# Kernel tuning notes

Hardware: AMD Instinct MI355X
Metric: run time of the kernel (lower is better)

The kernel has to match this reference:

```python
"""Hybrid decoder layer (Hymba-style parallel head groups).

Per layer i (pre-RMSNorm everywhere, plain residual adds):
  h = h + 1/2 * SwiGLU_1(RMSNorm(h))                       macaron half-step FFN
  u = RMSNorm(h); z = u @ W_in (one combined projection, columns partitioned)
    mLSTM group : 4 heads, causal depthwise conv + SiLU on q/k, exponential input gate,
                  sigmoid forget gate, stabilised matrix memory in chunkwise-parallel form,
                  per-head RMSNorm, sigmoid output gate
    FoX group   : 8 heads, softmax attention with logit[t,s] += sum_{s<j<=t} log f_j,
                  swept in 128-query blocks over the causal key prefix, per-head RMSNorm
  h = h + concat(mLSTM heads, FoX heads) @ W_out
  h = h + 1/2 * SwiGLU_2(RMSNorm(h))                       macaron half-step FFN
  h = h + sigmoid(RMSNorm(h) @ W_g) * RMSNorm(p[i] @ W_p)  gated per-layer embedding
out = RMSNorm(h)

Inputs:  x (BATCH, SEQ, D_MODEL) f32, p (DEPTH, BATCH, SEQ, D_PLE) f32, per-layer weights
         stacked on a leading DEPTH axis.
Output:  (BATCH, SEQ, D_MODEL).
"""
import jax, jax.numpy as jnp
from jax import lax
import numpy as np

D_MODEL = 1024
BATCH = 8
SEQ = 4096
DEPTH = 1

D_PLE = 256
D_FF = 2816
NH_M = 4
DV_M = D_MODEL // 8
DK_M = DV_M // 2
CHUNK_M = 64
CONV_W = 4
NH_F = 8
DH_F = D_MODEL // 16
Q_BLOCK = 128
D_MIX = NH_M * DV_M + NH_F * DH_F
IN_SIZES = (2 * NH_M * DK_M, NH_M * DV_M, NH_M * DV_M, 2 * NH_M,
            NH_F * DH_F, NH_F * DH_F, NH_F * DH_F, NH_F)
N_IN = sum(IN_SIZES)
EPS = 1e-6
MLSTM_F_BIAS = 3.0
FOX_F_BIAS = 2.0


def rmsnorm(x, g):
    xf = x.astype(jnp.float32)
    y = xf * lax.rsqrt(jnp.mean(xf * xf, axis=-1, keepdims=True) + EPS)
    return (y * g.astype(jnp.float32)).astype(x.dtype)


def swiglu(x, w_gate, w_up, w_down):
    return (jax.nn.silu(x @ w_gate) * (x @ w_up)) @ w_down


def causal_depthwise_conv(x, w):
    return lax.conv_general_dilated(
        x, w[:, None, :].astype(x.dtype), window_strides=(1,),
        padding=[(w.shape[0] - 1, 0)], dimension_numbers=("NWC", "WIO", "NWC"),
        feature_group_count=x.shape[-1])


def head_rmsnorm(t, g):
    B, S, NH, DH = t.shape
    return rmsnorm(t, g.reshape(NH, DH)).reshape(B, S, NH * DH)


def mlstm_chunkwise(q, k, v, i_pre, f_pre):
    """Stabilised mLSTM, chunkwise-parallel. q,k (B,NH,S,DK), v (B,NH,S,DV), i_pre,f_pre (B,NH,S), f32.
    Recurrent meaning: C_t = f_t C_{t-1} + i_t k_t v_t^T, n_t = f_t n_{t-1} + i_t k_t,
    h_t = (q_t C_t) / max(|q_t . n_t|, 1), i_t = exp(i_pre), f_t = sigmoid(f_pre).
    """
    B, NH, S, DK = q.shape
    DV = v.shape[-1]
    L = CHUNK_M
    NC = S // L
    q = q.reshape(B, NH, NC, L, DK) * DK ** -0.5
    k = k.reshape(B, NH, NC, L, DK)
    v = v.reshape(B, NH, NC, L, DV)
    log_i = i_pre.reshape(B, NH, NC, L)
    log_f = jax.nn.log_sigmoid(f_pre).reshape(B, NH, NC, L)
    b = jnp.cumsum(log_f, axis=-1)
    g = b[..., -1]
    a = g[..., None] - b + log_i

    def step(carry, xs):
        C, n, m = carry
        k_c, v_c, a_c, g_c = xs
        m_new = jnp.maximum(g_c + m, jnp.max(a_c, axis=-1))
        decay = jnp.exp(g_c + m - m_new)
        w = jnp.exp(a_c - m_new[..., None])
        C_new = decay[..., None, None] * C + jnp.einsum("bhl,bhld,bhle->bhde", w, k_c, v_c)
        n_new = decay[..., None] * n + jnp.einsum("bhl,bhld->bhd", w, k_c)
        return (C_new, n_new, m_new), (C, n, m)

    init = (jnp.zeros((B, NH, DK, DV), jnp.float32), jnp.zeros((B, NH, DK), jnp.float32),
            jnp.zeros((B, NH), jnp.float32))
    xs = (jnp.moveaxis(k, 2, 0), jnp.moveaxis(v, 2, 0), jnp.moveaxis(a, 2, 0), jnp.moveaxis(g, 2, 0))
    _, (C_prev, n_prev, m_prev) = lax.scan(step, init, xs)
    C_prev = jnp.moveaxis(C_prev, 0, 2)
    n_prev = jnp.moveaxis(n_prev, 0, 2)
    m_prev = jnp.moveaxis(m_prev, 0, 2)

    inter = b + m_prev[..., None]
    causal = jnp.tril(jnp.ones((L, L), dtype=bool))
    D = jnp.where(causal, b[..., :, None] - b[..., None, :] + log_i[..., None, :], -jnp.inf)
    m_t = jnp.maximum(inter, jnp.max(D, axis=-1))
    w_inter = jnp.exp(inter - m_t)
    P = jnp.exp(D - m_t[..., None]) * jnp.einsum("bhcld,bhcsd->bhcls", q, k)
    num = (w_inter[..., None] * jnp.einsum("bhcld,bhcde->bhcle", q, C_prev)
           + jnp.einsum("bhcls,bhcse->bhcle", P, v))
    den = w_inter * jnp.einsum("bhcld,bhcd->bhcl", q, n_prev) + jnp.sum(P, axis=-1)
    h = num / jnp.maximum(jnp.abs(den), jnp.exp(-m_t))[..., None]
    return h.reshape(B, NH, S, DV)


def forgetting_attention(q, k, v, f_pre):
    """FoX: q,k,v (B,H,S,DH), f_pre (B,H,S). logit[t,s] = q_t.k_s/sqrt(d) + c_t - c_s, c = cumsum log f."""
    S = q.shape[2]
    scale = q.shape[-1] ** -0.5
    c = jnp.cumsum(jax.nn.log_sigmoid(f_pre.astype(jnp.float32)), axis=-1)
    outs = []
    for blk in range(S // Q_BLOCK):
        q0, q1 = blk * Q_BLOCK, (blk + 1) * Q_BLOCK
        logits = jnp.einsum("bhqd,bhkd->bhqk", q[:, :, q0:q1], k[:, :, :q1]).astype(jnp.float32) * scale
        logits = logits + c[:, :, q0:q1, None] - c[:, :, None, :q1]
        mask = (q0 + jnp.arange(Q_BLOCK))[:, None] >= jnp.arange(q1)[None, :]
        probs = jax.nn.softmax(jnp.where(mask, logits, -jnp.inf), axis=-1).astype(v.dtype)
        outs.append(jnp.einsum("bhqk,bhkd->bhqd", probs, v[:, :, :q1]))
    return jnp.concatenate(outs, axis=2)


def setup_inputs(seed: int = 0) -> dict:
    key = jax.random.key(seed)
    ks = jax.random.split(key, 24)
    f32 = jnp.float32

    def nrm(k, shape, fan_in):
        return jax.random.normal(k, shape, f32) * fan_in ** -0.5

    def gain(k, n):
        return 1.0 + 0.02 * jax.random.normal(k, (DEPTH, n), f32)

    b_gates = jnp.concatenate(
        [0.1 * jax.random.normal(ks[9], (DEPTH, NH_M), f32),
         MLSTM_F_BIAS + 0.1 * jax.random.normal(ks[10], (DEPTH, NH_M), f32)], axis=-1)
    return {
        "x": jax.random.normal(ks[0], (BATCH, SEQ, D_MODEL), f32),
        "p": jax.random.normal(ks[1], (DEPTH, BATCH, SEQ, D_PLE), f32),
        "ffn1_norm": gain(ks[2], D_MODEL),
        "ffn1_w_gate": nrm(ks[3], (DEPTH, D_MODEL, D_FF), D_MODEL),
        "ffn1_w_up": nrm(ks[4], (DEPTH, D_MODEL, D_FF), D_MODEL),
        "ffn1_w_down": nrm(ks[5], (DEPTH, D_FF, D_MODEL), D_FF),
        "mix_norm": gain(ks[6], D_MODEL),
        "w_in": nrm(ks[7], (DEPTH, D_MODEL, N_IN), D_MODEL),
        "conv_qk": nrm(ks[8], (DEPTH, CONV_W, 2 * NH_M * DK_M), CONV_W),
        "b_mlstm_gates": b_gates,
        "b_fox_f": FOX_F_BIAS + 0.1 * jax.random.normal(ks[11], (DEPTH, NH_F), f32),
        "mlstm_out_norm": gain(ks[12], NH_M * DV_M),
        "fox_out_norm": gain(ks[13], NH_F * DH_F),
        "w_out": nrm(ks[14], (DEPTH, D_MIX, D_MODEL), D_MIX),
        "ffn2_norm": gain(ks[15], D_MODEL),
        "ffn2_w_gate": nrm(ks[16], (DEPTH, D_MODEL, D_FF), D_MODEL),
        "ffn2_w_up": nrm(ks[17], (DEPTH, D_MODEL, D_FF), D_MODEL),
        "ffn2_w_down": nrm(ks[18], (DEPTH, D_FF, D_MODEL), D_FF),
        "ple_gate_norm": gain(ks[19], D_MODEL),
        "w_ple_gate": nrm(ks[20], (DEPTH, D_MODEL, D_MODEL), D_MODEL),
        "w_ple_proj": nrm(ks[21], (DEPTH, D_PLE, D_MODEL), D_PLE),
        "ple_proj_norm": gain(ks[22], D_MODEL),
        "final_norm": 1.0 + 0.02 * jax.random.normal(ks[23], (D_MODEL,), f32),
    }


def reference(x, p, ffn1_norm, ffn1_w_gate, ffn1_w_up, ffn1_w_down, mix_norm, w_in, conv_qk,
              b_mlstm_gates, b_fox_f, mlstm_out_norm, fox_out_norm, w_out, ffn2_norm,
              ffn2_w_gate, ffn2_w_up, ffn2_w_down, ple_gate_norm, w_ple_gate, w_ple_proj,
              ple_proj_norm, final_norm):
    B, S, _ = x.shape
    split_idx = [int(s) for s in np.cumsum(IN_SIZES)[:-1]]

    def heads(t, nh):
        return t.reshape(B, S, nh, -1).transpose(0, 2, 1, 3)

    h = x
    for i in range(DEPTH):
        h = h + 0.5 * swiglu(rmsnorm(h, ffn1_norm[i]), ffn1_w_gate[i], ffn1_w_up[i], ffn1_w_down[i])

        u = rmsnorm(h, mix_norm[i])
        z = u @ w_in[i]
        m_qk, m_v, m_o, m_if, f_q, f_k, f_v, f_f = jnp.split(z, split_idx, axis=-1)

        m_qk = jax.nn.silu(causal_depthwise_conv(m_qk, conv_qk[i]))
        m_q, m_k = jnp.split(m_qk, 2, axis=-1)
        gates = (m_if.astype(jnp.float32) + b_mlstm_gates[i].astype(jnp.float32)).transpose(0, 2, 1)
        h_m = mlstm_chunkwise(heads(m_q, NH_M).astype(jnp.float32), heads(m_k, NH_M).astype(jnp.float32),
                              heads(m_v, NH_M).astype(jnp.float32), gates[:, :NH_M], gates[:, NH_M:])
        h_m = h_m.astype(u.dtype).transpose(0, 2, 1, 3)
        y_m = head_rmsnorm(h_m, mlstm_out_norm[i]) * jax.nn.sigmoid(m_o)

        f_gate = (f_f + b_fox_f[i]).transpose(0, 2, 1)
        h_f = forgetting_attention(heads(f_q, NH_F), heads(f_k, NH_F), heads(f_v, NH_F), f_gate)
        y_f = head_rmsnorm(h_f.transpose(0, 2, 1, 3), fox_out_norm[i])

        h = h + jnp.concatenate([y_m, y_f], axis=-1) @ w_out[i]

        h = h + 0.5 * swiglu(rmsnorm(h, ffn2_norm[i]), ffn2_w_gate[i], ffn2_w_up[i], ffn2_w_down[i])

        gate = jax.nn.sigmoid(rmsnorm(h, ple_gate_norm[i]) @ w_ple_gate[i])
        h = h + gate * rmsnorm(p[i] @ w_ple_proj[i], ple_proj_norm[i])

    return rmsnorm(h, final_norm)
```

## Files before the change

kernel.hip:

```cpp
#include <hip/hip_runtime.h>
#include <hip/hip_cooperative_groups.h>
#include <hip/hip_bf16.h>
#include <cstdio>
#include <cstdint>
#include <cmath>
namespace cg = cooperative_groups;
namespace pg8 {
#define PG8_LAS __attribute__((address_space(3)))
typedef unsigned short bf16_t;
typedef short bf16x8 __attribute__((ext_vector_type(8)));
typedef float f32x4 __attribute__((ext_vector_type(4)));
typedef unsigned u32x4 __attribute__((ext_vector_type(4)));
constexpr int BM = 256, BK = 64, HALF = 128, HTB = HALF * BK * 2  , STAGE_BYTES = 8 * HTB, NXCD = 8, WGM = 8;

__host__ __device__ __forceinline__ int lds_byte(int r, int c) { const int st = (r >> 4) * 2 + (c >> 5), rr = r & 15, cc = c & 31, ob = rr * 64 + cc * 2; return st * 1024 + (ob ^ (((ob >> 9) & 1) << 5)); }
__host__ __device__ __forceinline__ void stage_rc(int b, int& R, int& C) { const int st = b / 1024, sb = b % 1024, swz = sb ^ (((sb >> 9) & 1) << 5); R = (st >> 1) * 16 + swz / 64; C = (st & 1) * 32 + (swz % 64) / 2; }
__host__ __device__ __forceinline__ int perm32(int rho) { const int n = rho >> 4, i = rho & 15; return 8 * (i >> 2) + 4 * n + (i & 3); }

struct Unit { int pm, pn; };
struct Gemm { const bf16_t* A; const bf16_t* Bt; int M, N, K; };

struct StaticOrder {
    int nM, nN, nwg, G, c;
    __host__ __device__ void init(int M, int N, int G_, int c_) { nM = M / BM; nN = N / BM; nwg = nM * nN; G = G_; c = c_; }
// ... 331 lines not shown
  const bf16*Kh=K+rowbase*DM+h*D,*Vh=V+rowbase*DM+h*D;
  const unsigned lds0=(unsigned)(uintptr_t)shm;
  float*wsf=(float*)(shm+LDS_WS)+wid*64;
  const bf16*ksrc=Kh+(long)lane*DM+wid*8;
  const bf16*vsrc=Vh+(long)(16*(wid&3)+(lane>>2))*DM+(wid>>2)*32+(lane&3)*8;
  const unsigned kdst=lds0+LDS_K+wid*1024, vdst=lds0+LDS_V+wid*1024;
  #define DMA_K(t,slot) glds16(ksrc+(long)(t)*KVBLK*DM,(unsigned)__builtin_amdgcn_readfirstlane(kdst+(slot)))
  #define DMA_V(t,slot) glds16(vsrc+(long)(t)*KVBLK*DM,(unsigned)__builtin_amdgcn_readfirstlane(vdst+(slot)))
  const int vb0=(int)(lds0+LDS_V)+((lane>>4)&1)*32+(lane&3)*8+(4*hi+((lane&15)>>2))*64;
  const char*Kbase=shm+LDS_K; bf16x8 kf[8];
  const lds_cptr shm3=(lds_cptr)shm; const lds_cptr kp0=shm3+LDS_K+hi*1024+r32*16; const lds_cptr vp0=shm3+LDS_V+((lane>>4)&1)*32+(lane&3)*8+(4*hi+((lane&15)>>2))*64;
  const int NT=(q0+QB)/KVBLK;
  DMA_K(0,0);DMA_V(0,0);DMA_K(1,SLOTB);
  bf16x8 qr[4];
  #pragma unroll
  for(int d0=0;d0<4;++d0)qr[d0]=*reinterpret_cast<const bf16x8*>(&Qw[(long)r32*DM+d0*16+hi*8]);
  float l_reg=0.f;f32x16 o[2];o[0]=f32x16{};o[1]=f32x16{};
  const int qrel=wid*QBLK+r32;
  float aq=cl[q0+qrel];
  #define CINIT(C0,C1,t) do{ const lds_f4ptr cp_=(lds_f4ptr)(cl+64*(t)+4*hi); _Pragma("unroll") for(int j_=0;j_<4;++j_){ const f32x4_t v0_=cp_[2*j_],v1_=cp_[8+2*j_]; _Pragma("unroll") for(int i_=0;i_<4;++i_){ C0[4*j_+i_]=aq-v0_[i_]; C1[4*j_+i_]=aq-v1_[i_]; } } }while(0)
  #define CMASK(P0,P1,t) do{int jb_=(t)-(NT-4); if(jb_>=0)cmask(P0,P1,jb_,qrel,hi);}while(0)
  bool resc=false;
  #define START(P0,P1) do{ const float rm=rowmax(P0,P1); resc=false; \
    { const float dl=rm; aq=fsub_s(aq,dl); \
      _Pragma("unroll") for(int r=0;r<16;++r){P0[r]=fsub_s(P0[r],dl);P1[r]=fsub_s(P1[r],dl);} } \
    _Pragma("unroll") for(int r=0;r<16;++r)P0[r]=__builtin_amdgcn_exp2f(P0[r]); }while(0)
  #define RESC() do{ if(resc){ asm volatile("s_waitcnt lgkmcnt(0)":::"memory"); \
      _Pragma("unroll") for(int d_=0;d_<2;++d_) _Pragma("unroll") for(int r=0;r<16;++r)o[d_][r]*=wsf[crow(r,hi)]; } }while(0)
  f32x16 pA0,pA1,pB0,pB1;
  int sl_prev=0,sl_cur=0,sl_next=SLOTB;
  #define ROT() do{sl_prev=sl_cur;sl_cur=sl_next;sl_next=(sl_next==(NSLOT-1)*SLOTB)?0:sl_next+SLOTB;}while(0)
  DMA_K(2,2*SLOTB);
  WAIT_BAR(3);
  CINIT(pA0,pA1,0);qkt(pA0,pA1,Kbase,qr,r32,hi);asm volatile("s_nop 15\n\ts_nop 7":"+v"(pA0),"+v"(pA1));CMASK(pA0,pA1,0);
  START(pA0,pA1);
  _Pragma("unroll") for(int r=0;r<16;++r)pA1[r]=__builtin_amdgcn_exp2f(pA1[r]);
  WAIT_BAR(0);
  DMA_K(3,0);DMA_V(1,SLOTB);
  ROT();
  kload8(kf,kp0+sl_cur);
  WAIT_BAR(2);
  s16x4 vlo[8],vhi[8]; u32x4 pw0,pw1,pw2,pw3;
  #define PKW(P,B) cvtpk_s(P[B],P[B+1])
  #define PAF(k) __builtin_bit_cast(bf16x8,pw##k)
  #define VFR(i) (bf16x8){vlo[i][0],vlo[i][1],vlo[i][2],vlo[i][3],vhi[i][0],vhi[i][1],vhi[i][2],vhi[i][3]}
  #define PIN(x) asm volatile("":"+v"(x))
  #define MX3(a,b,c) __builtin_fmaxf(__builtin_fmaxf((a),(b)),(c))
// ... 137 lines not shown
}
__device__ __forceinline__ void p0_transpose_item(const float* __restrict__ W, int K, int N, bf16* WT, int map, const float* __restrict__ gain, LAS float* scr, int item, int lane) {
    const int nblk = (N + 31) / 32, kb = item / nblk, nb = item % nblk, k0 = 64 * kb, n0 = 32 * nb;
    const int nin = n0 + (lane & 31); const bool ok = nin < N;
#pragma unroll 8
    for (int i = 0; i < 32; ++i) { const int kk = 2 * i + (lane >> 5); float v = ok ? W[(size_t)(k0 + kk) * N + nin] : 0.f; if (gain) v *= gain[k0 + kk]; scr[kk * 33 + (lane & 31)] = v; }
    LDS_WAIT(); asm volatile("" ::: "memory");
    const int c = lane & 7;
#pragma unroll
    for (int j = 0; j < 4; ++j) { const int n = (lane >> 3) + 8 * j; const LAS float* s = scr + (8 * c) * 33 + n;
        v4u o; o.x = pk2(s[0 * 33], s[1 * 33]); o.y = pk2(s[2 * 33], s[3 * 33]); o.z = pk2(s[4 * 33], s[5 * 33]); o.w = pk2(s[6 * 33], s[7 * 33]);
        if (n0 + n < N) *(v4u*)(WT + (size_t)wmap(map, n0 + n) * K + k0 + 8 * c) = o; }
    LDS_WAIT(); asm volatile("" ::: "memory");
}

constexpr int LDS_LD = 72;
__device__ __forceinline__ bf16x8 frag(const LAS bf16* X, int r0, int k0, int lane) { return *(const LAS bf16x8*)(X + (r0 + (lane & 15)) * LDS_LD + k0 + 8 * (lane >> 4)); }
#define MMA16(a, b, c) __builtin_amdgcn_mfma_f32_16x16x32_bf16((a), (b), (c), 0, 0, 0)

struct Ptrs {
    const float* gates; float *barr, *rarr, *nloc, *nprev, *garr, *mloc, *mprev, *ut; bf16 *ct, *qkc, *z, *ymix; const float *conv, *gm;
};

__device__ __forceinline__ void mlstm_local_item(int ci, LAS unsigned char* lds, const Ptrs& P) {
    const int tid = threadIdx.x, lane = tid & 63, wid = tid >> 6;
    const int bh = ci >> 6, c = ci & 63, b = bh >> 2, h = bh & 3;
    const size_t row0 = (size_t)b * SEQL + (size_t)c * 64;
    LAS bf16* KwT = (LAS bf16*)lds;
    LAS bf16* VT = (LAS bf16*)(lds + 9216);
    LAS float* wv = (LAS float*)(lds + 9216 + 18432);
    if (wid == 0) {
        const float ip = P.gates[(row0 + lane) * 16 + h], fp = P.gates[(row0 + lane) * 16 + 4 + h];
        float bc = logsig_f(fp);
#pragma unroll
        for (int o = 1; o < 64; o <<= 1) { const float t = __shfl_up(bc, o); if (lane >= o) bc += t; }
        const float g = __shfl(bc, 63);
        const float r = ip - bc; float rm = r;
#pragma unroll
        for (int o = 1; o < 64; o <<= 1) rm = fmaxf(rm, __shfl_xor(rm, o));
        wv[lane] = __expf(r - rm);
        P.barr[ci * 64 + lane] = bc; P.rarr[ci * 64 + lane] = r; if (lane == 0) { P.garr[ci] = g; P.mloc[ci] = g + rm; }
    }
    const int cg8 = tid & 15, tl = tid >> 4, isk = cg8 >> 3, zc = isk * 256 + h * 64 + (cg8 & 7) * 8;
    float kv[2][8];
    {
        float cw[4][8];
#pragma unroll
        for (int j = 0; j < 4; ++j) { const f32x4 a = *(const f32x4*)(P.conv + j * 512 + zc), d = *(const f32x4*)(P.conv + j * 512 + zc + 4);
#pragma unroll
            for (int i = 0; i < 4; ++i) { cw[j][i] = a[i]; cw[j][4 + i] = d[i]; } }
#pragma unroll
        for (int p = 0; p < 2; ++p) { const int t = tl + 32 * p, tpos = c * 64 + t; float a[8];
#pragma unroll
            for (int i = 0; i < 8; ++i) a[i] = 0.f;
#pragma unroll
            for (int j = 0; j < 4; ++j) { const int tp = tpos - 3 + j;
                if (tp >= 0) { const v4u zz = *(const v4u*)(P.z + ((size_t)b * SEQL + tp) * 3072 + zc);
#pragma unroll
                    for (int k = 0; k < 4; ++k) { a[2 * k] += cw[j][2 * k] * bf2f(zz[k] & 0xffffu); a[2 * k + 1] += cw[j][2 * k + 1] * __uint_as_float(zz[k] & 0xffff0000u); } } }
            const float sc = isk ? 1.0f : 0.125f;
#pragma unroll
            for (int i = 0; i < 8; ++i) { a[i] = a[i] * sigm_f(a[i]) * sc; kv[p][i] = a[i]; }
            v4u o; o.x = pk2(a[0], a[1]); o.y = pk2(a[2], a[3]); o.z = pk2(a[4], a[5]); o.w = pk2(a[6], a[7]);
            *(v4u*)(P.qkc + (row0 + t) * 512 + zc) = o; }
    }
#pragma unroll
    for (int p = 0; p < 2; ++p) { const int s = tl + 32 * p; const v4u vv = *(const v4u*)(P.z + (row0 + s) * 3072 + 512 + h * 128 + cg8 * 8);
#pragma unroll
        for (int k = 0; k < 4; ++k) { VT[(cg8 * 8 + 2 * k) * LDS_LD + s] = (bf16)(vv[k] & 0xffffu); VT[(cg8 * 8 + 2 * k + 1) * LDS_LD + s] = (bf16)(vv[k] >> 16); } }
    __syncthreads();
    if (isk) {
#pragma unroll
        for (int p = 0; p < 2; ++p) { const int t = tl + 32 * p; const float w = wv[t];
#pragma unroll
            for (int i = 0; i < 8; ++i) KwT[((cg8 & 7) * 8 + i) * LDS_LD + t] = (bf16)f2bf(kv[p][i] * w); }
    }
    __syncthreads();
    {
        f32x4 acc[4];
#pragma unroll
        for (int dj = 0; dj < 4; ++dj) acc[dj] = (f32x4){0.f, 0.f, 0.f, 0.f};
#pragma unroll
        for (int ks = 0; ks < 2; ++ks) { const bf16x8 a = frag(VT, 16 * wid, ks * 32, lane);
#pragma unroll
            for (int dj = 0; dj < 4; ++dj) acc[dj] = MMA16(a, frag(KwT, 16 * dj, ks * 32, lane), acc[dj]); }
        float* up = P.ut + (size_t)ci * 8192;
#pragma unroll
        for (int dj = 0; dj < 4; ++dj)
#pragma unroll
            for (int r = 0; r < 4; ++r) up[(16 * wid + 4 * (lane >> 4) + r) * 64 + 16 * dj + (lane & 15)] = acc[dj][r];
    }
    if (wid == 0) { float s = 0.f;
#pragma unroll 8
        for (int i = 0; i < 64; ++i) s += bf2f(KwT[lane * LDS_LD + i]);
        P.nloc[ci * 64 + lane] = s; }
    __syncthreads();
}

__device__ __forceinline__ void mlstm_out_item(int ci, LAS unsigned char* lds, const Ptrs& P) {
    const int tid = threadIdx.x, lane = tid & 63, wid = tid >> 6;
    const int bh = ci >> 6, c = ci & 63, b = bh >> 2, h = bh & 3;
    const size_t row0 = (size_t)b * SEQL + (size_t)c * 64;
    LAS bf16* Qs = (LAS bf16*)lds; LAS bf16* Qw = (LAS bf16*)(lds + 9216); LAS bf16* Ks = (LAS bf16*)(lds + 18432); LAS bf16* Ps = (LAS bf16*)(lds + 27648);
    LAS bf16* VT = (LAS bf16*)(lds + 36864); LAS bf16* CTs = (LAS bf16*)(lds + 55296); LAS float* NUM = (LAS float*)(lds + 73728);
    LAS float* rvec = (LAS float*)(lds + 107520); LAS float* Mt = rvec + 64; LAS float* wint = rvec + 128; LAS float* emt = rvec + 192; LAS float* npv = rvec + 256; LAS float* denom = rvec + 320;
    if (wid == 0) {
        const float r = P.rarr[ci * 64 + lane], bt = P.barr[ci * 64 + lane], mp = P.mprev[ci];
        float cm = r;
#pragma unroll
        for (int o = 1; o < 64; o <<= 1) { const float t = __shfl_up(cm, o); if (lane >= o) cm = fmaxf(cm, t); }
        const float M = fmaxf(mp, cm);
        rvec[lane] = r; Mt[lane] = M; wint[lane] = __expf(mp - M); emt[lane] = __expf(-bt - M); npv[lane] = P.nprev[ci * 64 + lane];
    }
    const int t8 = tid >> 3, part = tid & 7;
    { const v4u q = *(const v4u*)(P.qkc + (row0 + t8) * 512 + h * 64 + part * 8); *(LAS v4u*)(Qs + t8 * LDS_LD + part * 8) = q;
      const v4u k = *(const v4u*)(P.qkc + (row0 + t8) * 512 + 256 + h * 64 + part * 8); *(LAS v4u*)(Ks + t8 * LDS_LD + part * 8) = k; }
#pragma unroll
    for (int p = 0; p < 2; ++p) { const int idx = tid + 512 * p, e = idx >> 3, pp = idx & 7; const v4u cc = *(const v4u*)(P.ct + (size_t)ci * 8192 + e * 64 + pp * 8); *(LAS v4u*)(CTs + e * LDS_LD + pp * 8) = cc; }
    { const int cg8 = tid & 15, tl = tid >> 4;
#pragma unroll
      for (int p = 0; p < 2; ++p) { const int s = tl + 32 * p; const v4u vv = *(const v4u*)(P.z + (row0 + s) * 3072 + 512 + h * 128 + cg8 * 8);
#pragma unroll
        for (int k = 0; k < 4; ++k) { VT[(cg8 * 8 + 2 * k) * LDS_LD + s] = (bf16)(vv[k] & 0xffffu); VT[(cg8 * 8 + 2 * k + 1) * LDS_LD + s] = (bf16)(vv[k] >> 16); } } }
    __syncthreads();
    { const float w = wint[t8]; const v4u q = *(const LAS v4u*)(Qs + t8 * LDS_LD + part * 8); v4u o;
#pragma unroll
      for (int k = 0; k < 4; ++k) o[k] = pk2(bf2f(q[k] & 0xffffu) * w, __uint_as_float(q[k] & 0xffff0000u) * w);
      *(LAS v4u*)(Qw + t8 * LDS_LD + part * 8) = o; }
    {
        const int ti = wid >> 1;
#pragma unroll
        for (int jj = 0; jj < 2; ++jj) { const int sj = 2 * (wid & 1) + jj; f32x4 acc = (f32x4){0.f, 0.f, 0.f, 0.f};
            if (sj <= ti) {
#pragma unroll
                for (int ks = 0; ks < 2; ++ks) acc = MMA16(frag(Qs, 16 * ti, ks * 32, lane), frag(Ks, 16 * sj, ks * 32, lane), acc);
            }
            const int s = 16 * sj + (lane & 15); const float rs = rvec[s];
#pragma unroll
            for (int r = 0; r < 4; ++r) { const int t = 16 * ti + 4 * (lane >> 4) + r; const float pv = (s <= t) ? __expf(rs - Mt[t]) * acc[r] : 0.f; Ps[t * LDS_LD + s] = (bf16)f2bf(pv); } }
    }
    __syncthreads();
    {
        const v4u q = *(const LAS v4u*)(Qs + t8 * LDS_LD + part * 8), pp = *(const LAS v4u*)(Ps + t8 * LDS_LD + part * 8); float dot = 0.f, ps = 0.f;
#pragma unroll
        for (int k = 0; k < 4; ++k) { dot += bf2f(q[k] & 0xffffu) * npv[part * 8 + 2 * k] + __uint_as_float(q[k] & 0xffff0000u) * npv[part * 8 + 2 * k + 1]; ps += bf2f(pp[k] & 0xffffu) + __uint_as_float(pp[k] & 0xffff0000u); }
        float v = wint[t8] * dot + ps; v += __shfl_xor(v, 1); v += __shfl_xor(v, 2); v += __shfl_xor(v, 4);
        if (part == 0) denom[t8] = fmaxf(fabsf(v), emt[t8]);
    }
    {
        const int ti = wid >> 1, eh = wid & 1; f32x4 acc[4];
#pragma unroll
        for (int ej = 0; ej < 4; ++ej) acc[ej] = (f32x4){0.f, 0.f, 0.f, 0.f};
#pragma unroll
        for (int ks = 0; ks < 2; ++ks) { const bf16x8 a = frag(Qw, 16 * ti, ks * 32, lane);
#pragma unroll
            for (int ej = 0; ej < 4; ++ej) acc[ej] = MMA16(a, frag(CTs, 64 * eh + 16 * ej, ks * 32, lane), acc[ej]); }
#pragma unroll
        for (int ks = 0; ks < 2; ++ks) { const bf16x8 a = frag(Ps, 16 * ti, ks * 32, lane);
#pragma unroll
            for (int ej = 0; ej < 4; ++ej) acc[ej] = MMA16(a, frag(VT, 64 * eh + 16 * ej, ks * 32, lane), acc[ej]); }
#pragma unroll
        for (int ej = 0; ej < 4; ++ej)
#pragma unroll
            for (int r = 0; r < 4; ++r) NUM[(16 * ti + 4 * (lane >> 4) + r) * 132 + 64 * eh + 16 * ej + (lane & 15)] = acc[ej][r];
    }
    __syncthreads();
    {
        const float rd = 1.0f / denom[t8]; float hv[16]; float ss = 0.f;
#pragma unroll
        for (int i = 0; i < 4; ++i) { const f32x4 x = *(const LAS f32x4*)(NUM + t8 * 132 + part * 16 + 4 * i);
#pragma unroll
            for (int k = 0; k < 4; ++k) { hv[4 * i + k] = x[k] * rd; ss += hv[4 * i + k] * hv[4 * i + k]; } }
        ss += __shfl_xor(ss, 1); ss += __shfl_xor(ss, 2); ss += __shfl_xor(ss, 4);
        const float rs = 1.0f / sqrtf(ss * (1.0f / 128.0f) + 1e-6f);
        const bf16* mo = P.z + (row0 + t8) * 3072 + 1024 + h * 128 + part * 16; const float* gmp = P.gm + h * 128 + part * 16; bf16* yo = P.ymix + (row0 + t8) * 1024 + h * 128 + part * 16;
#pragma unroll
        for (int hh = 0; hh < 2; ++hh) { const v4u mv = *(const v4u*)(mo + 8 * hh); const f32x4 g0 = *(const f32x4*)(gmp + 8 * hh), g1 = *(const f32x4*)(gmp + 8 * hh + 4); float y[8];
#pragma unroll
            for (int k = 0; k < 4; ++k) { const float m0 = bf2f(mv[k] & 0xffffu), m1 = __uint_as_float(mv[k] & 0xffff0000u); const float ga = k < 2 ? g0[2 * k] : g1[2 * k - 4], gb = k < 2 ? g0[2 * k + 1] : g1[2 * k - 3];
                y[2 * k] = hv[8 * hh + 2 * k] * rs * ga * sigm_f(m0); y[2 * k + 1] = hv[8 * hh + 2 * k + 1] * rs * gb * sigm_f(m1); }
            v4u o; o.x = pk2(y[0], y[1]); o.y = pk2(y[2], y[3]); o.z = pk2(y[4], y[5]); o.w = pk2(y[6], y[7]);
            *(v4u*)(yo + 8 * hh) = o; }
    }
    __syncthreads();
}

typedef unsigned u32;
#define RLX_AGENT __ATOMIC_RELAXED, __HIP_MEMORY_SCOPE_AGENT
#define XB_TMO      128
#define XB_XCNT(j)  (256  + 64 * (j))
#define XB_XSUB(j)  (1280 + 64 * (j))
#define XB_XGEN(j)  (2304 + 64 * (j))
#define XB_TOP      3328
#define XB_TOPGEN   3392
#define XCD_BAR_WORDS 3456
#define XB_SPIN_CAP (1u << 18)

__device__ __forceinline__ unsigned xb_ld(unsigned* p)              { return __hip_atomic_load(p, __ATOMIC_RELAXED, __HIP_MEMORY_SCOPE_AGENT); }
__device__ __forceinline__ unsigned xb_add(unsigned* p, unsigned v) { return __hip_atomic_fetch_add(p, v, __ATOMIC_RELAXED, __HIP_MEMORY_SCOPE_AGENT); }
__device__ __forceinline__ unsigned xb_xcc_id() { return (unsigned)__builtin_amdgcn_s_getreg((3 << 11) | 20) & 0xFu; }
#define XB_SPIN(cond, bar) do { unsigned _sp = 0; while (cond) { __builtin_amdgcn_s_sleep(1); \
    if ((++_sp & 255u) == 0u) { if (xb_ld(&(bar)[XB_TMO])) break; if (_sp > XB_SPIN_CAP) { atomicAdd(&(bar)[XB_TMO], 1u); break; } } } } while (0)

struct XcdBarrier {
    unsigned* bar; unsigned x;
    volatile LAS unsigned* st;
};
// ... 63 lines not shown
#define WPG ((bf16*)(args.ws + WS_WPG))
#define WPP ((bf16*)(args.ws + WS_WPP))
#define GATES ((float*)(args.ws + WS_GATES))
#define CLG ((float*)(args.ws + WS_CL))
#define SS0 ((float*)(args.ws + WS_SS0))
#define SS1 ((float*)(args.ws + WS_SS1))
#define SS2 ((float*)(args.ws + WS_SS2))
#define SS3 ((float*)(args.ws + WS_SS3))
#define SS4 ((float*)(args.ws + WS_SS4))
#define SSP ((float*)(args.ws + WS_SSP))
#define XN ((bf16*)(args.ws + WS_XN))
#define ACT ((bf16*)(args.ws + WS_ACTZ))
#define Z ((bf16*)(args.ws + WS_ACTZ))
#define YMIX ((bf16*)(args.ws + WS_YMIX))
#define PROJ ((bf16*)(args.ws + WS_YMIX))
#define PB ((bf16*)(args.ws + WS_PB))
#define MKPTRS() Ptrs P; { unsigned char* ws_ = args.ws; P.gates = (const float*)(ws_ + WS_GATES); P.barr = (float*)(ws_ + WS_BARR); P.rarr = (float*)(ws_ + WS_RARR); P.nloc = (float*)(ws_ + WS_NLOC); P.nprev = (float*)(ws_ + WS_NPREV); \
    P.garr = (float*)(ws_ + WS_GARR); P.mloc = (float*)(ws_ + WS_MLOC); P.mprev = (float*)(ws_ + WS_MPREV); P.ut = (float*)(ws_ + WS_UT); P.ct = (bf16*)(ws_ + WS_CT); \
    P.qkc = (bf16*)(ws_ + WS_XN); P.z = (bf16*)(ws_ + WS_ACTZ); P.ymix = (bf16*)(ws_ + WS_YMIX); P.conv = args.in[8]; P.gm = args.in[11]; }
    const int lo = args.ph_lo, hi = args.ph_hi;
#ifndef PH_MASK
#define PH_MASK 0xFFF
#endif
#define IN(k) (((PH_MASK >> (k)) & 1) && lo <= (k) && (k) < hi)
#define SEAM(k) do { if (IN(k) && IN((k) + 1)) { if ((k) == 0) grid.sync(); else xcd_barrier(bar); } } while (0)
    const int gw = vcu * NWAVES + wave, NGW = G * NWAVES;
    if (tid < 8) ((LAS unsigned*)(lds + 131072))[tid] = 0u;
    __syncthreads();
    XcdBarrier bar; bar.bar = (unsigned*)args.ws; bar.x = 0; bar.st = nullptr;
    if (hi - lo > 1) bar = xcd_barrier_post((unsigned*)args.ws, (volatile LAS unsigned*)(lds + 131072));

    if (IN(0)) {
        LAS float* scr = (LAS float*)(lds + wave * 16384);
        constexpr int I_GU = 16 * 88, I_D = 44 * 32, I_IN = 16 * 97, I_O = 16 * 32, I_PP = 4 * 32;
        constexpr int NITEMS = 4 * I_GU + 2 * I_D + I_IN + 2 * I_O + I_PP;
        for (int it = gw; it < NITEMS; it += NGW) {
            int r = it, wi, gi = -1, K = DM_, N = DFF, map = 0; size_t wso;
            if (r < I_GU) { wi = 3; gi = 2; wso = WS_W1GU; map = 1; }
            else if ((r -= I_GU) < I_GU) { wi = 4; gi = 2; wso = WS_W1GU; map = 2; }
            else if ((r -= I_GU) < I_D) { wi = 5; wso = WS_W1D; K = DFF; N = DM_; }
            else if ((r -= I_D) < I_IN) { wi = 7; gi = 6; wso = WS_WIN; N = 3088; map = 3; }
            else if ((r -= I_IN) < I_O) { wi = 13; wso = WS_WOUT; N = DM_; }
            else if ((r -= I_O) < I_GU) { wi = 15; gi = 14; wso = WS_W2GU; map = 1; }
            else if ((r -= I_GU) < I_GU) { wi = 16; gi = 14; wso = WS_W2GU; map = 2; }
            else if ((r -= I_GU) < I_D) { wi = 17; wso = WS_W2D; K = DFF; N = DM_; }
            else if ((r -= I_D) < I_O) { wi = 19; gi = 18; wso = WS_WPG; N = DM_; }
            else { r -= I_O; wi = 20; wso = WS_WPP; K = DPLE; N = DM_; }
            p0_transpose_item(args.in[wi], K, N, (bf16*)(args.ws + wso), map, gi >= 0 ? args.in[gi] : nullptr, scr, r, lane);
        }
        { v4u* zp = (v4u*)(WIN + (size_t)3088 * 1024); const int nz = (WIN_ROWS - 3088) * 1024 * 2 / 16;
          for (int i = bx * NTHR + tid; i < nz; i += G * NTHR) zp[i] = (v4u){0u, 0u, 0u, 0u}; }
        for (int m = gw; m < Mrows; m += NGW) {
            const f32x4* xr = (const f32x4*)(args.in[0] + (size_t)m * 1024) + lane; f32x4 v[4]; float s = 0.f;
#pragma unroll
            for (int j = 0; j < 4; ++j) { v[j] = xr[64 * j]; s += (v[j][0] * v[j][0] + v[j][1] * v[j][1]) + (v[j][2] * v[j][2] + v[j][3] * v[j][3]); }
#pragma unroll
            for (int o = 1; o < 64; o <<= 1) s += __shfl_xor(s, o);
            unsigned long long* o8 = (unsigned long long*)(XN + (size_t)m * 1024) + lane;
#pragma unroll
            for (int j = 0; j < 4; ++j) o8[64 * j] = (unsigned long long)pk2(v[j][0], v[j][1]) | ((unsigned long long)pk2(v[j][2], v[j][3]) << 32);
            if (lane < 16) SS0[(size_t)m * 16 + lane] = lane == 0 ? s : 0.f;
        }
        { const f32x4* pp = (const f32x4*)args.in[1]; unsigned long long* po = (unsigned long long*)PB; const int n4 = Mrows * DPLE / 4;
          for (int i = bx * NTHR + tid; i < n4; i += G * NTHR) { const f32x4 v = pp[i]; po[i] = (unsigned long long)pk2(v[0], v[1]) | ((unsigned long long)pk2(v[2], v[3]) << 32); } }
    }
    SEAM(0);
    if (IN(1)) { pg8::Gemm g{XN, W1GU, Mrows, 2 * DFF, DM_}; pg8::StaticOrder S; S.init(Mrows, 2 * DFF, G, bx);
        pg8::EpiSwiGLU E{ACT, SS0, DFF}; pg8::gemm_phase<pg8::EpiSwiGLU, pg8::StaticOrder, true, true>(lds, g, S, E); }
    SEAM(1);
    if (IN(2)) { pg8::Gemm g{ACT, W1D, Mrows, DM_, DFF}; pg8::StaticOrder S; S.init(Mrows, DM_, G, bx);
        pg8::EpiResid E{args.in[0], H, XN, SS1, 0.5f}; pg8::gemm_phase<pg8::EpiResid, pg8::StaticOrder, true, true>(lds, g, S, E); }
    SEAM(2);
    if (IN(3)) { pg8::Gemm g{XN, WIN, Mrows, WIN_ROWS, DM_}; pg8::StaticOrder S; S.init(Mrows, WIN_ROWS, G, bx);
        pg8::EpiZ E{Z, GATES, SS1, args.in[9], args.in[10], 0.125f * 1.4426950408889634f}; pg8::gemm_phase<pg8::EpiZ, pg8::StaticOrder, true, true>(lds, g, S, E); }
    SEAM(3);
    if (IN(4)) {
        if (wave == 7 && vcu < 64) {
            const int b = vcu >> 3, h = vcu & 7; const float* gp = GATES + ((size_t)b * SEQL + lane * 64) * 16 + 8 + h; float s = 0.f;
#pragma unroll 8
            for (int j = 0; j < 64; ++j) s += logsig_f(gp[j * 16]);
            float inc = s;
#pragma unroll
            for (int o = 1; o < 64; o <<= 1) { const float t = __shfl_up(inc, o); if (lane >= o) inc += t; }
            float run = inc - s; float* co = CLG + (size_t)vcu * SEQL + lane * 64;
#pragma unroll 8
            for (int j = 0; j < 64; ++j) { run += logsig_f(gp[j * 16]); co[j] = run * 1.4426950408889634f; }
        }
        MKPTRS();
        for (int it = vcu; it < 2048; it += G) mlstm_local_item(it, lds, P);
    }
    SEAM(4);
    if (IN(5)) {
        MKPTRS();
        const float* __restrict__ ut = P.ut; bf16* __restrict__ ct = P.ct;
        for (int eid = bx * NTHR + tid; eid < 32 * 8192; eid += G * NTHR) {
            const int bh = eid >> 13, idx = eid & 8191; float C = 0.f, m = 0.f;
            for (int c0 = 0; c0 < 64; c0 += 8) { float u[8];
#pragma unroll
                for (int j = 0; j < 8; ++j) u[j] = ut[((size_t)(bh * 64 + c0 + j) << 13) + idx];
#pragma unroll
                for (int j = 0; j < 8; ++j) { const int ci = bh * 64 + c0 + j; const float g = P.garr[ci], ml = P.mloc[ci]; const float mn = fmaxf(g + m, ml);
                    ct[((size_t)ci << 13) + idx] = (bf16)f2bf(C); if (idx == 0) P.mprev[ci] = m;
                    C = __expf(g + m - mn) * C + __expf(ml - mn) * u[j]; m = mn; } }
        }
        for (int eid = bx * NTHR + tid; eid < 32 * 64; eid += G * NTHR) {
            const int bh = eid >> 6, d = eid & 63; float n = 0.f, m = 0.f;
            for (int c = 0; c < 64; ++c) { const int ci = bh * 64 + c; const float g = P.garr[ci], ml = P.mloc[ci]; const float mn = fmaxf(g + m, ml);
                P.nprev[ci * 64 + d] = n; n = __expf(g + m - mn) * n + __expf(ml - mn) * P.nloc[ci * 64 + d]; m = mn; }
        }
    }
    SEAM(5);
    if (IN(6)) {
        { MKPTRS();
        for (int it = vcu; it < 2048; it += G) mlstm_out_item(it, lds, P); }
        __syncthreads();
        LAS float* cl = (LAS float*)(lds + 86016); int cur_bh = -1;
        const int nu = (1024 + G - 1) / G;
        for (int i = 0; i < nu; ++i) {
            int bh, qb;
            if (G == 256) { const int s = vcu & 3; bh = vcu >> 2; qb = (i == 0) ? s : (i == 1) ? 7 - s : (i == 2) ? 8 + s : 15 - s; }
            else { const int idx = i * G + vcu; if (idx >= 1024) break; bh = idx >> 4; qb = idx & 15; }
            if (bh != cur_bh) { __syncthreads();
                for (int k = tid; k < SEQL / 4; k += NTHR) *(LAS f32x4*)(cl + 4 * k) = *(const f32x4*)(CLG + (size_t)bh * SEQL + 4 * k);
                cur_bh = bh; __syncthreads(); }
            attn_body::attn_unit<8>(bh >> 3, bh & 7, qb, (const attn_body::bf16*)(Z + 1536), (const attn_body::bf16*)(Z + 2048), (const attn_body::bf16*)(Z + 2560), (attn_body::bf16*)(YMIX + 512), (char*)lds_raw, (attn_body::lds_fptr)cl, args.in[12]);
        }
    }
    SEAM(6);
    if (IN(7)) { pg8::Gemm g{YMIX, WOUT, Mrows, DM_, DM_}; pg8::StaticOrder S; S.init(Mrows, DM_, G, bx);
        pg8::EpiResid E{H, H, XN, SS2, 1.0f}; pg8::gemm_phase<pg8::EpiResid, pg8::StaticOrder, true, true>(lds, g, S, E); }
    SEAM(7);
    if (IN(8)) { pg8::Gemm g{XN, W2GU, Mrows, 2 * DFF, DM_}; pg8::StaticOrder S; S.init(Mrows, 2 * DFF, G, bx);
        pg8::EpiSwiGLU E{ACT, SS2, DFF}; pg8::gemm_phase<pg8::EpiSwiGLU, pg8::StaticOrder, true, true>(lds, g, S, E); }
    SEAM(8);
    if (IN(9)) {
        { pg8::Gemm g{ACT, W2D, Mrows, DM_, DFF}; pg8::StaticOrder S; S.init(Mrows, DM_, G, bx);
          pg8::EpiResid E{H, H, XN, SS3, 0.5f}; pg8::gemm_phase<pg8::EpiResid, pg8::StaticOrder, true, true>(lds, g, S, E); }
        { pg8::Gemm g{PB, WPP, Mrows, DM_, DPLE}; pg8::StaticOrder S; S.init(Mrows, DM_, G, bx);
          pg8::EpiProj E{PROJ, SSP}; pg8::gemm_phase<pg8::EpiProj, pg8::StaticOrder, true, true>(lds, g, S, E); }
    }
    SEAM(9);
    if (IN(10)) { pg8::Gemm g{XN, WPG, Mrows, DM_, DM_}; pg8::StaticOrder S; S.init(Mrows, DM_, G, bx);
        pg8::EpiPle E{H, PROJ, SS3, SSP, args.in[21], SS4}; pg8::gemm_phase<pg8::EpiPle, pg8::StaticOrder, true, true>(lds, g, S, E); }
    SEAM(10);
    if (IN(11)) {
        const f32x4* gf = (const f32x4*)args.in[22];
        for (int m = gw; m < Mrows; m += NGW) { const float rs = pg8::row_rstd(SS4, m); f32x4* hp = (f32x4*)(H + (size_t)m * 1024) + lane;
#pragma unroll
            for (int j = 0; j < 4; ++j) { const f32x4 v = hp[64 * j]; hp[64 * j] = v * rs * gf[64 * j + lane]; } }
    }
#undef IN
#undef SEAM
}

extern "C" void kernel_launch(void* const* d_in, const int* in_sizes, int n_in, void* d_out, int out_size, void* d_ws, size_t ws_size, hipStream_t stream) {
// ... 24 lines not shown
```

Measured before the change: 2.242 ms.

## Software-pipeline mLSTM local/out item global loads into registers across iterations

After: 2.208 ms. Within noise of the previous version (-1.5%).

```diff
diff --git a/kernel.hip b/kernel.hip
--- a/kernel.hip
+++ b/kernel.hip
@@ -377,7 +377,7 @@
   #define CMASK(P0,P1,t) do{int jb_=(t)-(NT-4); if(jb_>=0)cmask(P0,P1,jb_,qrel,hi);}while(0)
   bool resc=false;
   #define START(P0,P1) do{ const float rm=rowmax(P0,P1); resc=false; \
-    { const float dl=rm; aq=fsub_s(aq,dl); \
+    { const float dl=__builtin_fmaxf(rm,0.f);     aq=fsub_s(aq,dl); \
       _Pragma("unroll") for(int r=0;r<16;++r){P0[r]=fsub_s(P0[r],dl);P1[r]=fsub_s(P1[r],dl);} } \
     _Pragma("unroll") for(int r=0;r<16;++r)P0[r]=__builtin_amdgcn_exp2f(P0[r]); }while(0)
   #define RESC() do{ if(resc){ asm volatile("s_waitcnt lgkmcnt(0)":::"memory"); \
@@ -561,7 +561,20 @@
     const float* gates; float *barr, *rarr, *nloc, *nprev, *garr, *mloc, *mprev, *ut; bf16 *ct, *qkc, *z, *ymix; const float *conv, *gm;
 };
 
-__device__ __forceinline__ void mlstm_local_item(int ci, LAS unsigned char* lds, const Ptrs& P) {
+struct LocRegs { v4u zq[2][4]; v4u vv[2]; float ip, fp; };
+__device__ __forceinline__ void loc_load(LocRegs& R, int ci, const Ptrs& P) {
+    const int tid = threadIdx.x, lane = tid & 63, wid = tid >> 6;
+    const int bh = ci >> 6, c = ci & 63, b = bh >> 2, h = bh & 3;
+    const size_t row0 = (size_t)b * SEQL + (size_t)c * 64;
+    const int cg8 = tid & 15, tl = tid >> 4, isk = cg8 >> 3, zc = isk * 256 + h * 64 + (cg8 & 7) * 8;
+#pragma unroll
+    for (int p = 0; p < 2; ++p) { const int tpos = c * 64 + tl + 32 * p;
+#pragma unroll
+        for (int j = 0; j < 4; ++j) { int tp = tpos - 3 + j; tp = tp < 0 ? 0 : tp; R.zq[p][j] = *(const v4u*)(P.z + ((size_t)b * SEQL + tp) * 3072 + zc); }
+        R.vv[p] = *(const v4u*)(P.z + (row0 + tl + 32 * p) * 3072 + 512 + h * 128 + cg8 * 8); }
+    if (wid == 0) { R.ip = P.gates[(row0 + lane) * 16 + h]; R.fp = P.gates[(row0 + lane) * 16 + 4 + h]; } else { R.ip = 0.f; R.fp = 0.f; }
+}
+__device__ __forceinline__ void loc_compute(const LocRegs& R, int ci, LAS unsigned char* lds, const Ptrs& P) {
     const int tid = threadIdx.x, lane = tid & 63, wid = tid >> 6;
     const int bh = ci >> 6, c = ci & 63, b = bh >> 2, h = bh & 3;
     const size_t row0 = (size_t)b * SEQL + (size_t)c * 64;
@@ -569,12 +582,11 @@
     LAS bf16* VT = (LAS bf16*)(lds + 9216);
     LAS float* wv = (LAS float*)(lds + 9216 + 18432);
     if (wid == 0) {
-        const float ip = P.gates[(row0 + lane) * 16 + h], fp = P.gates[(row0 + lane) * 16 + 4 + h];
-        float bc = logsig_f(fp);
+        float bc = logsig_f(R.fp);
 #pragma unroll
         for (int o = 1; o < 64; o <<= 1) { const float t = __shfl_up(bc, o); if (lane >= o) bc += t; }
         const float g = __shfl(bc, 63);
-        const float r = ip - bc; float rm = r;
+        const float r = R.ip - bc; float rm = r;
 #pragma unroll
         for (int o = 1; o < 64; o <<= 1) rm = fmaxf(rm, __shfl_xor(rm, o));
         wv[lane] = __expf(r - rm);
@@ -593,10 +605,9 @@
 #pragma unroll
             for (int i = 0; i < 8; ++i) a[i] = 0.f;
 #pragma unroll
-            for (int j = 0; j < 4; ++j) { const int tp = tpos - 3 + j;
-                if (tp >= 0) { const v4u zz = *(const v4u*)(P.z + ((size_t)b * SEQL + tp) * 3072 + zc);
-#pragma unroll
-                    for (int k = 0; k < 4; ++k) { a[2 * k] += cw[j][2 * k] * bf2f(zz[k] & 0xffffu); a[2 * k + 1] += cw[j][2 * k + 1] * __uint_as_float(zz[k] & 0xffff0000u); } } }
+            for (int j = 0; j < 4; ++j) { const float ok = (tpos - 3 + j) >= 0 ? 1.0f : 0.0f; const v4u zz = R.zq[p][j];
+#pragma unroll
+                for (int k = 0; k < 4; ++k) { a[2 * k] += (cw[j][2 * k] * ok) * bf2f(zz[k] & 0xffffu); a[2 * k + 1] += (cw[j][2 * k + 1] * ok) * __uint_as_float(zz[k] & 0xffff0000u); } }
             const float sc = isk ? 1.0f : 0.125f;
 #pragma unroll
             for (int i = 0; i < 8; ++i) { a[i] = a[i] * sigm_f(a[i]) * sc; kv[p][i] = a[i]; }
@@ -604,7 +615,7 @@
             *(v4u*)(P.qkc + (row0 + t) * 512 + zc) = o; }
     }
 #pragma unroll
-    for (int p = 0; p < 2; ++p) { const int s = tl + 32 * p; const v4u vv = *(const v4u*)(P.z + (row0 + s) * 3072 + 512 + h * 128 + cg8 * 8);
+    for (int p = 0; p < 2; ++p) { const int s = tl + 32 * p; const v4u vv = R.vv[p];
 #pragma unroll
         for (int k = 0; k < 4; ++k) { VT[(cg8 * 8 + 2 * k) * LDS_LD + s] = (bf16)(vv[k] & 0xffffu); VT[(cg8 * 8 + 2 * k + 1) * LDS_LD + s] = (bf16)(vv[k] >> 16); } }
     __syncthreads();
@@ -635,8 +646,34 @@
         P.nloc[ci * 64 + lane] = s; }
     __syncthreads();
 }
-
-__device__ __forceinline__ void mlstm_out_item(int ci, LAS unsigned char* lds, const Ptrs& P) {
+__device__ __forceinline__ void mlstm_local_phase(int first, int step, int n, LAS unsigned char* lds, const Ptrs& P) {
+    LocRegs A, B; int it = first;
+    if (it < n) loc_load(A, it, P);
+    while (it < n) {
+        const int n1 = it + step; if (n1 < n) loc_load(B, n1, P);
+        loc_compute(A, it, lds, P);
+        it = n1; if (it >= n) break;
+        const int n2 = it + step; if (n2 < n) loc_load(A, n2, P);
+        loc_compute(B, it, lds, P);
+        it = n2;
+    }
+}
+
+struct OutRegs { v4u q, k, ct[2], vv[2], mo[2]; float r, bt, mp, np; };
+__device__ __forceinline__ void out_load(OutRegs& R, int ci, const Ptrs& P) {
+    const int tid = threadIdx.x, lane = tid & 63, wid = tid >> 6;
+    const int bh = ci >> 6, c = ci & 63, b = bh >> 2, h = bh & 3;
+    const size_t row0 = (size_t)b * SEQL + (size_t)c * 64;
+    const int t8 = tid >> 3, part = tid & 7, cg8 = tid & 15, tl = tid >> 4;
+    R.q = *(const v4u*)(P.qkc + (row0 + t8) * 512 + h * 64 + part * 8);
+    R.k = *(const v4u*)(P.qkc + (row0 + t8) * 512 + 256 + h * 64 + part * 8);
+#pragma unroll
+    for (int p = 0; p < 2; ++p) { const int idx = tid + 512 * p, e = idx >> 3, pp = idx & 7; R.ct[p] = *(const v4u*)(P.ct + (size_t)ci * 8192 + e * 64 + pp * 8);
+        R.vv[p] = *(const v4u*)(P.z + (row0 + tl + 32 * p) * 3072 + 512 + h * 128 + cg8 * 8);
+        R.mo[p] = *(const v4u*)(P.z + (row0 + t8) * 3072 + 1024 + h * 128 + part * 16 + 8 * p); }
+    if (wid == 0) { R.r = P.rarr[ci * 64 + lane]; R.bt = P.barr[ci * 64 + lane]; R.mp = P.mprev[ci]; R.np = P.nprev[ci * 64 + lane]; } else { R.r = 0.f; R.bt = 0.f; R.mp = 0.f; R.np = 0.f; }
+}
+__device__ __forceinline__ void out_compute(const OutRegs& R, int ci, LAS unsigned char* lds, const Ptrs& P) {
     const int tid = threadIdx.x, lane = tid & 63, wid = tid >> 6;
     const int bh = ci >> 6, c = ci & 63, b = bh >> 2, h = bh & 3;
     const size_t row0 = (size_t)b * SEQL + (size_t)c * 64;
@@ -644,25 +681,23 @@
     LAS bf16* VT = (LAS bf16*)(lds + 36864); LAS bf16* CTs = (LAS bf16*)(lds + 55296); LAS float* NUM = (LAS float*)(lds + 73728);
     LAS float* rvec = (LAS float*)(lds + 107520); LAS float* Mt = rvec + 64; LAS float* wint = rvec + 128; LAS float* emt = rvec + 192; LAS float* npv = rvec + 256; LAS float* denom = rvec + 320;
     if (wid == 0) {
-        const float r = P.rarr[ci * 64 + lane], bt = P.barr[ci * 64 + lane], mp = P.mprev[ci];
-        float cm = r;
+        float cm = R.r;
 #pragma unroll
         for (int o = 1; o < 64; o <<= 1) { const float t = __shfl_up(cm, o); if (lane >= o) cm = fmaxf(cm, t); }
-        const float M = fmaxf(mp, cm);
-        rvec[lane] = r; Mt[lane] = M; wint[lane] = __expf(mp - M); emt[lane] = __expf(-bt - M); npv[lane] = P.nprev[ci * 64 + lane];
+        const float M = fmaxf(R.mp, cm);
+        rvec[lane] = R.r; Mt[lane] = M; wint[lane] = __expf(R.mp - M); emt[lane] = __expf(-R.bt - M); npv[lane] = R.np;
     }
     const int t8 = tid >> 3, part = tid & 7;
-    { const v4u q = *(const v4u*)(P.qkc + (row0 + t8) * 512 + h * 64 + part * 8); *(LAS v4u*)(Qs + t8 * LDS_LD + part * 8) = q;
-      const v4u k = *(const v4u*)(P.qkc + (row0 + t8) * 512 + 256 + h * 64 + part * 8); *(LAS v4u*)(Ks + t8 * LDS_LD + part * 8) = k; }
-#pragma unroll
-    for (int p = 0; p < 2; ++p) { const int idx = tid + 512 * p, e = idx >> 3, pp = idx & 7; const v4u cc = *(const v4u*)(P.ct + (size_t)ci * 8192 + e * 64 + pp * 8); *(LAS v4u*)(CTs + e * LDS_LD + pp * 8) = cc; }
+    *(LAS v4u*)(Qs + t8 * LDS_LD + part * 8) = R.q; *(LAS v4u*)(Ks + t8 * LDS_LD + part * 8) = R.k;
+#pragma unroll
+    for (int p = 0; p < 2; ++p) { const int idx = tid + 512 * p, e = idx >> 3, pp = idx & 7; *(LAS v4u*)(CTs + e * LDS_LD + pp * 8) = R.ct[p]; }
     { const int cg8 = tid & 15, tl = tid >> 4;
 #pragma unroll
-      for (int p = 0; p < 2; ++p) { const int s = tl + 32 * p; const v4u vv = *(const v4u*)(P.z + (row0 + s) * 3072 + 512 + h * 128 + cg8 * 8);
+      for (int p = 0; p < 2; ++p) { const int s = tl + 32 * p; const v4u vv = R.vv[p];
 #pragma unroll
         for (int k = 0; k < 4; ++k) { VT[(cg8 * 8 + 2 * k) * LDS_LD + s] = (bf16)(vv[k] & 0xffffu); VT[(cg8 * 8 + 2 * k + 1) * LDS_LD + s] = (bf16)(vv[k] >> 16); } } }
     __syncthreads();
-    { const float w = wint[t8]; const v4u q = *(const LAS v4u*)(Qs + t8 * LDS_LD + part * 8); v4u o;
+    { const float w = wint[t8]; const v4u q = R.q; v4u o;
 #pragma unroll
       for (int k = 0; k < 4; ++k) o[k] = pk2(bf2f(q[k] & 0xffffu) * w, __uint_as_float(q[k] & 0xffff0000u) * w);
       *(LAS v4u*)(Qw + t8 * LDS_LD + part * 8) = o; }
@@ -680,7 +715,7 @@
     }
     __syncthreads();
     {
-        const v4u q = *(const LAS v4u*)(Qs + t8 * LDS_LD + part * 8), pp = *(const LAS v4u*)(Ps + t8 * LDS_LD + part * 8); float dot = 0.f, ps = 0.f;
+        const v4u q = R.q, pp = *(const LAS v4u*)(Ps + t8 * LDS_LD + part * 8); float dot = 0.f, ps = 0.f;
 #pragma unroll
         for (int k = 0; k < 4; ++k) { dot += bf2f(q[k] & 0xffffu) * npv[part * 8 + 2 * k] + __uint_as_float(q[k] & 0xffff0000u) * npv[part * 8 + 2 * k + 1]; ps += bf2f(pp[k] & 0xffffu) + __uint_as_float(pp[k] & 0xffff0000u); }
         float v = wint[t8] * dot + ps; v += __shfl_xor(v, 1); v += __shfl_xor(v, 2); v += __shfl_xor(v, 4);
@@ -712,9 +747,9 @@
             for (int k = 0; k < 4; ++k) { hv[4 * i + k] = x[k] * rd; ss += hv[4 * i + k] * hv[4 * i + k]; } }
         ss += __shfl_xor(ss, 1); ss += __shfl_xor(ss, 2); ss += __shfl_xor(ss, 4);
         const float rs = 1.0f / sqrtf(ss * (1.0f / 128.0f) + 1e-6f);
-        const bf16* mo = P.z + (row0 + t8) * 3072 + 1024 + h * 128 + part * 16; const float* gmp = P.gm + h * 128 + part * 16; bf16* yo = P.ymix + (row0 + t8) * 1024 + h * 128 + part * 16;
-#pragma unroll
-        for (int hh = 0; hh < 2; ++hh) { const v4u mv = *(const v4u*)(mo + 8 * hh); const f32x4 g0 = *(const f32x4*)(gmp + 8 * hh), g1 = *(const f32x4*)(gmp + 8 * hh + 4); float y[8];
+        const float* gmp = P.gm + h * 128 + part * 16; bf16* yo = P.ymix + (row0 + t8) * 1024 + h * 128 + part * 16;
+#pragma unroll
+        for (int hh = 0; hh < 2; ++hh) { const v4u mv = R.mo[hh]; const f32x4 g0 = *(const f32x4*)(gmp + 8 * hh), g1 = *(const f32x4*)(gmp + 8 * hh + 4); float y[8];
 #pragma unroll
             for (int k = 0; k < 4; ++k) { const float m0 = bf2f(mv[k] & 0xffffu), m1 = __uint_as_float(mv[k] & 0xffff0000u); const float ga = k < 2 ? g0[2 * k] : g1[2 * k - 4], gb = k < 2 ? g0[2 * k + 1] : g1[2 * k - 3];
                 y[2 * k] = hv[8 * hh + 2 * k] * rs * ga * sigm_f(m0); y[2 * k + 1] = hv[8 * hh + 2 * k + 1] * rs * gb * sigm_f(m1); }
@@ -722,6 +757,18 @@
             *(v4u*)(yo + 8 * hh) = o; }
     }
     __syncthreads();
+}
+__device__ __forceinline__ void mlstm_out_phase(int first, int step, int n, LAS unsigned char* lds, const Ptrs& P) {
+    OutRegs A, B; int it = first;
+    if (it < n) out_load(A, it & 2047, P);
+    while (it < n) {
+        const int n1 = it + step; if (n1 < n) out_load(B, n1 & 2047, P);
+        out_compute(A, it & 2047, lds, P);
+        it = n1; if (it >= n) break;
+        const int n2 = it + step; if (n2 < n) out_load(A, n2 & 2047, P);
+        out_compute(B, it & 2047, lds, P);
+        it = n2;
+    }
 }
 
 typedef unsigned u32;
@@ -831,7 +878,11 @@
 #ifndef PH_MASK
 #define PH_MASK 0xFFF
 #endif
+#ifndef PROBE_REP
+#define PROBE_REP 0
+#endif
 #define IN(k) (((PH_MASK >> (k)) & 1) && lo <= (k) && (k) < hi)
+#define REPS(k) _Pragma("unroll") for (int rep_ = 0; rep_ < 1 + ((PROBE_REP >> (k)) & 1); ++rep_)
 #define SEAM(k) do { if (IN(k) && IN((k) + 1)) { if ((k) == 0) grid.sync(); else xcd_barrier(bar); } } while (0)
     const int gw = vcu * NWAVES + wave, NGW = G * NWAVES;
     if (tid < 8) ((LAS unsigned*)(lds + 131072))[tid] = 0u;
@@ -839,7 +890,7 @@
     XcdBarrier bar; bar.bar = (unsigned*)args.ws; bar.x = 0; bar.st = nullptr;
     if (hi - lo > 1) bar = xcd_barrier_post((unsigned*)args.ws, (volatile LAS unsigned*)(lds + 131072));
 
-    if (IN(0)) {
+    if (IN(0)) REPS(0) { if (rep_) xcd_barrier(bar);
         LAS float* scr = (LAS float*)(lds + wave * 16384);
         constexpr int I_GU = 16 * 88, I_D = 44 * 32, I_IN = 16 * 97, I_O = 16 * 32, I_PP = 4 * 32;
         constexpr int NITEMS = 4 * I_GU + 2 * I_D + I_IN + 2 * I_O + I_PP;
@@ -874,16 +925,16 @@
           for (int i = bx * NTHR + tid; i < n4; i += G * NTHR) { const f32x4 v = pp[i]; po[i] = (unsigned long long)pk2(v[0], v[1]) | ((unsigned long long)pk2(v[2], v[3]) << 32); } }
     }
     SEAM(0);
-    if (IN(1)) { pg8::Gemm g{XN, W1GU, Mrows, 2 * DFF, DM_}; pg8::StaticOrder S; S.init(Mrows, 2 * DFF, G, bx);
+    if (IN(1)) REPS(1) { if (rep_) xcd_barrier(bar); pg8::Gemm g{XN, W1GU, Mrows, 2 * DFF, DM_}; pg8::StaticOrder S; S.init(Mrows, 2 * DFF, G, bx);
         pg8::EpiSwiGLU E{ACT, SS0, DFF}; pg8::gemm_phase<pg8::EpiSwiGLU, pg8::StaticOrder, true, true>(lds, g, S, E); }
     SEAM(1);
-    if (IN(2)) { pg8::Gemm g{ACT, W1D, Mrows, DM_, DFF}; pg8::StaticOrder S; S.init(Mrows, DM_, G, bx);
+    if (IN(2)) REPS(2) { if (rep_) xcd_barrier(bar); pg8::Gemm g{ACT, W1D, Mrows, DM_, DFF}; pg8::StaticOrder S; S.init(Mrows, DM_, G, bx);
         pg8::EpiResid E{args.in[0], H, XN, SS1, 0.5f}; pg8::gemm_phase<pg8::EpiResid, pg8::StaticOrder, true, true>(lds, g, S, E); }
     SEAM(2);
-    if (IN(3)) { pg8::Gemm g{XN, WIN, Mrows, WIN_ROWS, DM_}; pg8::StaticOrder S; S.init(Mrows, WIN_ROWS, G, bx);
+    if (IN(3)) REPS(3) { if (rep_) xcd_barrier(bar); pg8::Gemm g{XN, WIN, Mrows, WIN_ROWS, DM_}; pg8::StaticOrder S; S.init(Mrows, WIN_ROWS, G, bx);
         pg8::EpiZ E{Z, GATES, SS1, args.in[9], args.in[10], 0.125f * 1.4426950408889634f}; pg8::gemm_phase<pg8::EpiZ, pg8::StaticOrder, true, true>(lds, g, S, E); }
     SEAM(3);
-    if (IN(4)) {
+    if (IN(4)) REPS(4) { if (rep_) xcd_barrier(bar);
         if (wave == 7 && vcu < 64) {
             const int b = vcu >> 3, h = vcu & 7; const float* gp = GATES + ((size_t)b * SEQL + lane * 64) * 16 + 8 + h; float s = 0.f;
 #pragma unroll 8
@@ -896,10 +947,10 @@
             for (int j = 0; j < 64; ++j) { run += logsig_f(gp[j * 16]); co[j] = run * 1.4426950408889634f; }
         }
         MKPTRS();
-        for (int it = vcu; it < 2048; it += G) mlstm_local_item(it, lds, P);
+        mlstm_local_phase(vcu, G, 2048, lds, P);
     }
     SEAM(4);
-    if (IN(5)) {
+    if (IN(5)) REPS(5) { if (rep_) xcd_barrier(bar);
         MKPTRS();
         const float* __restrict__ ut = P.ut; bf16* __restrict__ ct = P.ct;
         for (int eid = bx * NTHR + tid; eid < 32 * 8192; eid += G * NTHR) {
@@ -919,13 +970,13 @@
         }
     }
     SEAM(5);
-    if (IN(6)) {
+    if (IN(6)) { constexpr int R6 = 1 + ((PROBE_REP >> 6) & 1), R6A = 1 + ((PROBE_REP >> 7) & 1);
         { MKPTRS();
-        for (int it = vcu; it < 2048; it += G) mlstm_out_item(it, lds, P); }
+        mlstm_out_phase(vcu, G, 2048 * R6, lds, P); }
         __syncthreads();
         LAS float* cl = (LAS float*)(lds + 86016); int cur_bh = -1;
         const int nu = (1024 + G - 1) / G;
-        for (int i = 0; i < nu; ++i) {
+        for (int i2 = 0; i2 < nu * R6A; ++i2) { const int i = i2 % nu;
             int bh, qb;
             if (G == 256) { const int s = vcu & 3; bh = vcu >> 2; qb = (i == 0) ? s : (i == 1) ? 7 - s : (i == 2) ? 8 + s : 15 - s; }
             else { const int idx = i * G + vcu; if (idx >= 1024) break; bh = idx >> 4; qb = idx & 15; }
@@ -939,7 +990,7 @@
     if (IN(7)) { pg8::Gemm g{YMIX, WOUT, Mrows, DM_, DM_}; pg8::StaticOrder S; S.init(Mrows, DM_, G, bx);
         pg8::EpiResid E{H, H, XN, SS2, 1.0f}; pg8::gemm_phase<pg8::EpiResid, pg8::StaticOrder, true, true>(lds, g, S, E); }
     SEAM(7);
-    if (IN(8)) { pg8::Gemm g{XN, W2GU, Mrows, 2 * DFF, DM_}; pg8::StaticOrder S; S.init(Mrows, 2 * DFF, G, bx);
+    if (IN(8)) REPS(8) { if (rep_) xcd_barrier(bar); pg8::Gemm g{XN, W2GU, Mrows, 2 * DFF, DM_}; pg8::StaticOrder S; S.init(Mrows, 2 * DFF, G, bx);
         pg8::EpiSwiGLU E{ACT, SS2, DFF}; pg8::gemm_phase<pg8::EpiSwiGLU, pg8::StaticOrder, true, true>(lds, g, S, E); }
     SEAM(8);
     if (IN(9)) {
```
